# Performance work log

Measured on AMD Instinct MI355X. Metric: run time of the kernel, lower is better.

Reference implementation:

```python
"""One inference step (DEPTH layers) of a hybrid decoder: parallel short-gated-conv and
sliding-window GQA-with-sinks (ALiBi) branches, Griffin-style sigmoid-gated merge,
DeepNorm post-LayerNorm.

Inputs:
  x_prompt   (BATCH, SEQ, D_MODEL)          new sequences, positions 0..SEQ-1
  x_sample   (DEC_BATCH, DEC_SEQ, D_MODEL)   new tokens at positions PAST_LEN..PAST_LEN+DEC_SEQ-1
  cache_k    (DEPTH, DEC_BATCH, WINDOW, N_KV_HEADS, HEAD_DIM)  keys of positions PAST_LEN-WINDOW..PAST_LEN-1
  cache_v    (DEPTH, DEC_BATCH, WINDOW, N_KV_HEADS, HEAD_DIM)  values, same positions
  state_conv (DEPTH, DEC_BATCH, CONV_W-1, D_CONV)              last CONV_W-1 conv-input rows
  weights (leading DEPTH axis): w_in, conv_w, attn_sinks, w_conv_out, w_attn_out, w_out, ln_g, ln_b

Returns (y_prompt, y_sample, k_prompt, v_prompt, conv_prompt, k_sample, v_sample, conv_sample):
  y_prompt    (BATCH, SEQ, D_MODEL)
  y_sample    (DEC_BATCH, DEC_SEQ, D_MODEL)
  k_prompt    (DEPTH, BATCH, WINDOW, N_KV_HEADS, HEAD_DIM)      last WINDOW key rows of each prompt
  v_prompt    (DEPTH, BATCH, WINDOW, N_KV_HEADS, HEAD_DIM)
  conv_prompt (DEPTH, BATCH, CONV_W-1, D_CONV)
  k_sample    (DEPTH, DEC_BATCH, WINDOW, N_KV_HEADS, HEAD_DIM)  updated window buffers
  v_sample    (DEPTH, DEC_BATCH, WINDOW, N_KV_HEADS, HEAD_DIM)
  conv_sample (DEPTH, DEC_BATCH, CONV_W-1, D_CONV)
"""
import jax, jax.numpy as jnp
from jax import lax
import numpy as np

D_MODEL = 2048
BATCH = 8
SEQ = 2048
DEPTH = 1
DEC_BATCH = 128
DEC_SEQ = 8

D_CONV = D_MODEL // 2
CONV_W = 3
HEAD_DIM = 64
D_ATTN = D_MODEL // 2
N_HEADS = D_ATTN // HEAD_DIM
N_KV_HEADS = N_HEADS // 4
GROUP = N_HEADS // N_KV_HEADS
D_KV = N_KV_HEADS * HEAD_DIM
WINDOW = 128
BLOCK = WINDOW
LN_EPS = 1e-5
ALPHA = (2 * DEPTH) ** 0.25
BETA = (8 * DEPTH) ** -0.25
NEG = -1e30
SPLIT_SIZES = (D_CONV, D_CONV, D_CONV, D_CONV, D_ATTN, D_KV, D_KV, D_ATTN, D_MODEL, D_MODEL)
D_IN_TOTAL = sum(SPLIT_SIZES)
SPLIT_OFFSETS = tuple(int(o) for o in np.cumsum(SPLIT_SIZES)[:-1])


def layer_norm(x, g, b):
    xf = x.astype(jnp.float32)
    mu = jnp.mean(xf, axis=-1, keepdims=True)
    var = jnp.mean(jnp.square(xf - mu), axis=-1, keepdims=True)
    y = (xf - mu) * lax.rsqrt(var + LN_EPS) * g.astype(jnp.float32) + b.astype(jnp.float32)
    return y.astype(x.dtype)


def alibi_slopes():
    h = jnp.arange(1, N_HEADS + 1, dtype=jnp.float32)
    return (2.0 ** (-8.0 * h / N_HEADS)).reshape(N_KV_HEADS, GROUP)


def short_conv(u, prev, conv_w):
    L = u.shape[1]
    u_pad = jnp.concatenate([prev.astype(u.dtype), u], axis=1)
    y = conv_w[0] * u_pad[:, 0:L]
    for tap in range(1, CONV_W):
        y = y + conv_w[tap] * u_pad[:, tap:tap + L]
    return y, u_pad[:, -(CONV_W - 1):]


def sink_window_attend(q, k, v, delta, valid, sinks):
    s = jnp.einsum('...qkgd,...skd->...kgqs', q.astype(jnp.float32), k.astype(jnp.float32)) * (HEAD_DIM ** -0.5)
    s = s - alibi_slopes()[:, :, None, None] * delta
    s = jnp.where(valid, s, NEG)
    sink = sinks.astype(jnp.float32).reshape(N_KV_HEADS, GROUP)[:, :, None, None]
    m = jnp.maximum(jnp.max(s, axis=-1, keepdims=True), sink)
    p = jnp.exp(s - m)
    denom = jnp.sum(p, axis=-1, keepdims=True) + jnp.exp(sink - m)
    o = jnp.einsum('...kgqs,...skd->...qkgd', p / denom, v.astype(jnp.float32))
    return o.astype(q.dtype)


def prompt_window_attention(q, k, v, sinks):
    b, L = q.shape[0], q.shape[1]
    nb = L // BLOCK
    qb = q.reshape(b, nb, BLOCK, N_KV_HEADS, GROUP, HEAD_DIM)
    kb = k.reshape(b, nb, BLOCK, N_KV_HEADS, HEAD_DIM)
    vb = v.reshape(b, nb, BLOCK, N_KV_HEADS, HEAD_DIM)

    def band(t):
        prev = jnp.concatenate([jnp.zeros_like(t[:, :1]), t[:, :-1]], axis=1)
        return jnp.concatenate([prev, t], axis=2)

    i = jnp.arange(BLOCK)[:, None]
    j = jnp.arange(2 * BLOCK)[None, :]
    delta = BLOCK + i - j
    blk = jnp.arange(nb)[:, None, None]
    valid = (delta >= 0) & (delta <= WINDOW) & ((blk > 0) | (j >= BLOCK))
    o = sink_window_attend(qb, band(kb), band(vb), delta.astype(jnp.float32),
                           valid[:, None, None], sinks)
    return o.reshape(b, L, D_ATTN), k[:, -WINDOW:], v[:, -WINDOW:]


def sample_window_attention(q, k, v, sinks, cache_k, cache_v):
    b, lq = q.shape[0], q.shape[1]
    k_all = jnp.concatenate([cache_k.astype(k.dtype), k], axis=1)
    v_all = jnp.concatenate([cache_v.astype(v.dtype), v], axis=1)
    i = jnp.arange(lq)[:, None]
    j = jnp.arange(WINDOW + lq)[None, :]
    delta = WINDOW + i - j
    valid = (delta >= 0) & (delta <= WINDOW)
    o = sink_window_attend(q, k_all, v_all, delta.astype(jnp.float32), valid, sinks)
    return o.reshape(b, lq, D_ATTN), k_all[:, -WINDOW:], v_all[:, -WINDOW:]


def hybrid_layer(x, conv_prev, attend_fn, w_in, conv_w, w_conv_out, w_attn_out, w_out, ln_g, ln_b):
    bsz, L, _ = x.shape
    proj = jnp.einsum('bld,de->ble', x, w_in)
    gb, gc, h, z_c, q, k, v, z_a, gate_c, gate_a = jnp.split(proj, SPLIT_OFFSETS, axis=-1)
    conv_out, conv_state = short_conv(gc * h, conv_prev, conv_w)
    y_c = jax.nn.silu(z_c) * gb * conv_out
    q = q.reshape(bsz, L, N_KV_HEADS, GROUP, HEAD_DIM)
    k = k.reshape(bsz, L, N_KV_HEADS, HEAD_DIM)
    v = v.reshape(bsz, L, N_KV_HEADS, HEAD_DIM)
    o, k_state, v_state = attend_fn(q, k, v)
    y_a = jax.nn.silu(z_a) * o
    merged = (jax.nn.sigmoid(gate_c) * jnp.einsum('blc,cd->bld', y_c, w_conv_out)
              + jax.nn.sigmoid(gate_a) * jnp.einsum('bla,ad->bld', y_a, w_attn_out))
    out = jnp.einsum('bld,de->ble', merged, w_out)
    y = layer_norm(ALPHA * x + out, ln_g, ln_b)
    return y, k_state, v_state, conv_state


def setup_inputs(seed: int = 0) -> dict:
    key = jax.random.key(seed)
    ks = jax.random.split(key, 16)
    f32 = jnp.float32
    col_scale = jnp.asarray(np.concatenate([
        np.full(D_CONV, 1.0), np.full(D_CONV, 1.0), np.full(D_CONV, BETA), np.full(D_CONV, 1.0),
        np.full(D_ATTN, 1.0), np.full(D_KV, 1.0), np.full(D_KV, BETA), np.full(D_ATTN, 1.0),
        np.full(D_MODEL, 1.0), np.full(D_MODEL, 1.0)]).astype(np.float32))
    x_prompt = jax.random.normal(ks[0], (BATCH, SEQ, D_MODEL), f32)
    x_sample = jax.random.normal(ks[1], (DEC_BATCH, DEC_SEQ, D_MODEL), f32)
    cache_k = jax.random.normal(ks[2], (DEPTH, DEC_BATCH, WINDOW, N_KV_HEADS, HEAD_DIM), f32)
    cache_v = jax.random.normal(ks[3], (DEPTH, DEC_BATCH, WINDOW, N_KV_HEADS, HEAD_DIM), f32) * BETA
    state_conv = jax.random.normal(ks[4], (DEPTH, DEC_BATCH, CONV_W - 1, D_CONV), f32) * BETA
    w_in = jax.random.normal(ks[5], (DEPTH, D_MODEL, D_IN_TOTAL), f32) * (D_MODEL ** -0.5) * col_scale
    conv_w = jax.random.normal(ks[6], (DEPTH, CONV_W, D_CONV), f32) * (CONV_W ** -0.5)
    attn_sinks = jax.random.normal(ks[7], (DEPTH, N_HEADS), f32) * 0.5
    w_conv_out = jax.random.normal(ks[8], (DEPTH, D_CONV, D_MODEL), f32) * (D_CONV ** -0.5) * BETA
    w_attn_out = jax.random.normal(ks[9], (DEPTH, D_ATTN, D_MODEL), f32) * (D_ATTN ** -0.5) * BETA
    w_out = jax.random.normal(ks[10], (DEPTH, D_MODEL, D_MODEL), f32) * (D_MODEL ** -0.5) * BETA
    ln_g = 1.0 + 0.02 * jax.random.normal(ks[11], (DEPTH, D_MODEL), f32)
    ln_b = 0.02 * jax.random.normal(ks[12], (DEPTH, D_MODEL), f32)
    return {"x_prompt": x_prompt, "x_sample": x_sample, "cache_k": cache_k, "cache_v": cache_v,
            "state_conv": state_conv, "w_in": w_in, "conv_w": conv_w, "attn_sinks": attn_sinks,
            "w_conv_out": w_conv_out, "w_attn_out": w_attn_out, "w_out": w_out,
            "ln_g": ln_g, "ln_b": ln_b}


def reference(x_prompt, x_sample, cache_k, cache_v, state_conv, w_in, conv_w, attn_sinks,
              w_conv_out, w_attn_out, w_out, ln_g, ln_b):
    xp, xs = x_prompt, x_sample
    kp_l, vp_l, cp_l, ks_l, vs_l, cs_l = [], [], [], [], [], []
    for l in range(DEPTH):
        sinks = attn_sinks[l]
        conv_zero = jnp.zeros((xp.shape[0], CONV_W - 1, D_CONV), xp.dtype)
        xp, kp, vp, cp = hybrid_layer(
            xp, conv_zero,
            lambda q, k, v, s_=sinks: prompt_window_attention(q, k, v, s_),
            w_in[l], conv_w[l], w_conv_out[l], w_attn_out[l], w_out[l], ln_g[l], ln_b[l])
        ck, cv = cache_k[l], cache_v[l]
        xs, k_s, v_s, c_s = hybrid_layer(
            xs, state_conv[l],
            lambda q, k, v, s_=sinks, ck_=ck, cv_=cv: sample_window_attention(q, k, v, s_, ck_, cv_),
            w_in[l], conv_w[l], w_conv_out[l], w_attn_out[l], w_out[l], ln_g[l], ln_b[l])
        kp_l.append(kp); vp_l.append(vp); cp_l.append(cp)
        ks_l.append(k_s); vs_l.append(v_s); cs_l.append(c_s)
    k_prompt = jnp.stack(kp_l)
    v_prompt = jnp.stack(vp_l)
    conv_prompt = jnp.stack(cp_l)
    k_sample = jnp.stack(ks_l)
    v_sample = jnp.stack(vs_l)
    conv_sample = jnp.stack(cs_l)
    return (xp, xs, k_prompt, v_prompt, conv_prompt, k_sample, v_sample, conv_sample)
```

## Files before the change

### kernel.hip

```cpp
#include <hip/hip_runtime.h>
#include <hip/hip_cooperative_groups.h>
#include <cstdio>
#include <cstdint>
namespace cg = cooperative_groups;

#define LAS __attribute__((address_space(3)))
typedef unsigned short bf16_t;
typedef short bf16x8 __attribute__((ext_vector_type(8)));
typedef short s16x4 __attribute__((ext_vector_type(4)));
typedef float f32x4 __attribute__((ext_vector_type(4)));
typedef float f32x16 __attribute__((ext_vector_type(16)));
typedef unsigned u32x4 __attribute__((ext_vector_type(4)));
typedef unsigned u32x2 __attribute__((ext_vector_type(2)));
typedef int i32x4 __attribute__((ext_vector_type(4)));
typedef int i32x8 __attribute__((ext_vector_type(8)));

constexpr int DM = 2048, MP = 16384, MS = 1024, MT = MP + MS, NIN = 10752, SEQ = 2048;
constexpr float LOG2E = 1.4426950408889634f;
constexpr float QSCALE = 0.125f * LOG2E;
constexpr float ALPHA = 1.189207115002721f;
constexpr float LN_EPS = 1e-5f;
constexpr float WSC = 64.f, MSC = 16.f, XSC = 8.f, YCSC = 8.f, YASC = 16.f;
constexpr size_t O_Y = 0, O_KP = (size_t)MT * DM, O_VP = O_KP + 8 * 128 * 256, O_CP = O_VP + 8 * 128 * 256, O_KS = O_CP + 8 * 2 * 1024,
                 O_VS = O_KS + (size_t)128 * 128 * 256, O_CS = O_VS + (size_t)128 * 128 * 256, O_END = O_CS + 128 * 2 * 1024;
// ... 186 lines not shown
#pragma unroll
            for (int ai = 0; ai < 2; ++ai)
#pragma unroll
                for (int m = 0; m < 4; ++m) {
                    const int row = row0 + ai * 128 + m * 16;
#pragma unroll
                    for (int bj = 0; bj < 2; ++bj) {
                        const int ch = pn * 128 + bj * 64 + wc * 16 + fq * 4;
                        const f32x4 uu = acc[ai][bj][m][0] * acc[ai][bj][m][1];
                        u32x2 wu_; wu_.x = cvt_pk_bf16(uu[0], uu[1]); wu_.y = cvt_pk_bf16(uu[2], uu[3]);
                        *(u32x2*)(U + (size_t)row * 1024 + ch) = wu_;
                        if (row < MP) { const int t = row & (SEQ - 1); if (t >= SEQ - 2) *(f32x4*)(out + O_CP + (size_t)((row >> 11) * 2 + (t - (SEQ - 2))) * 1024 + ch) = uu; }
                        else { const int r2 = row - MP, i = r2 & 7; if (i >= 6) *(f32x4*)(out + O_CS + (size_t)((r2 >> 3) * 2 + (i - 6)) * 1024 + ch) = uu; }
                    }
                }
        } else {
            bf16_t* dst = (pn == 8) ? Kb : Vb;
            const size_t op = (pn == 8) ? O_KP : O_VP, os = (pn == 8) ? O_KS : O_VS;
            const int col0 = wc * 32 + 8 * fq;
#pragma unroll
            for (int ai = 0; ai < 2; ++ai)
#pragma unroll
                for (int m = 0; m < 4; ++m) {
                    const int row = row0 + ai * 128 + m * 16; float* dp = nullptr;
                    if (row < MP) { const int t = row & (SEQ - 1); if (t >= SEQ - 128) dp = out + op + (size_t)((row >> 11) * 128 + (t - (SEQ - 128))) * 256; }
                    else { const int r2 = row - MP; dp = out + os + (size_t)((r2 >> 3) * 128 + 120 + (r2 & 7)) * 256; }
#pragma unroll
                    for (int bj = 0; bj < 2; ++bj) {
                        const f32x4 v0 = acc[ai][bj][m][0], v1 = acc[ai][bj][m][1];
                        u32x4 w; w.x = cvt_pk_bf16(v0[0], v0[1]); w.y = cvt_pk_bf16(v0[2], v0[3]); w.z = cvt_pk_bf16(v1[0], v1[1]); w.w = cvt_pk_bf16(v1[2], v1[3]);
                        *(u32x4*)(dst + (size_t)row * 256 + col0 + bj * 128) = w;
                        if (dp) { float* p = dp + bj * 128 + col0; *(f32x4*)p = v0; *(f32x4*)(p + 4) = v1; }
                    }
                }
        }
    }
};
struct Epi1f {
    static constexpr bool MID = false;
    static constexpr bool PERM = true;
    unsigned char* ws; bf16_t* S;
    __device__ __forceinline__ void operator()(const f32x4 (&acc)[2][2][4][2], const pg8::Unit& u, int wr, int wc, int fr, int fq) const {
        const int row0 = u.pm * 256 + wr * 64 + fr, pn = u.pn;
        constexpr float US = 1.0f / (XSC * WSC);
        if (pn < 8) {
#pragma unroll
            for (int ai = 0; ai < 2; ++ai)
#pragma unroll
                for (int m = 0; m < 4; ++m) {
                    const int row = row0 + ai * 128 + m * 16;
#pragma unroll
                    for (int bj = 0; bj < 2; ++bj) {
                        const int ch = pn * 128 + bj * 64 + wc * 16 + fq * 4;
                        const f32x4 gz = acc[ai][bj][m][0] * acc[ai][bj][m][1] * (US * US); f32x4 sv;
#pragma unroll
                        for (int e = 0; e < 4; ++e) sv[e] = gz[e] * __builtin_amdgcn_rcpf(1.0f + __builtin_amdgcn_exp2f(acc[ai][bj][m][1][e] * (-US * LOG2E)));
                        u32x2 w_; w_.x = cvt_pk_bf16(sv[0], sv[1]); w_.y = cvt_pk_bf16(sv[2], sv[3]);
                        *(u32x2*)(S + (size_t)row * 1024 + ch) = w_;
                    }
                }
        } else {
            if (pn >= 32) {
                if (pn < 40) {
#pragma unroll
                    for (int ai = 0; ai < 2; ++ai)
#pragma unroll
                        for (int m = 0; m < 4; ++m) {
                            const int row = row0 + ai * 128 + m * 16;
#pragma unroll
                            for (int bj = 0; bj < 2; ++bj) {
                                const int ch = (pn - 32) * 128 + bj * 64 + wc * 16 + fq * 4;
                                const f32x4 uu = acc[ai][bj][m][0] * acc[ai][bj][m][1] * (US * US);
                                u32x2 wu_; wu_.x = cvt_pk_bf16(uu[0], uu[1]); wu_.y = cvt_pk_bf16(uu[2], uu[3]);
                                *(u32x2*)((bf16_t*)(ws + W_U) + (size_t)row * 1024 + ch) = wu_;
                            }
                        }
                } else {
                    bf16_t* dst = (bf16_t*)(ws + (pn == 40 ? W_K : W_V));
#pragma unroll
                    for (int ai = 0; ai < 2; ++ai)
#pragma unroll
                        for (int m = 0; m < 4; ++m) {
                            bf16_t* rowp = dst + (size_t)(row0 + ai * 128 + m * 16) * 256 + wc * 32 + 8 * fq;
#pragma unroll
                            for (int bj = 0; bj < 2; ++bj) {
                                const f32x4 v0 = acc[ai][bj][m][0] * US, v1 = acc[ai][bj][m][1] * US;
                                u32x4 w; w.x = cvt_pk_bf16(v0[0], v0[1]); w.y = cvt_pk_bf16(v0[2], v0[3]); w.z = cvt_pk_bf16(v1[0], v1[1]); w.w = cvt_pk_bf16(v1[2], v1[3]);
                                *(u32x4*)(rowp + bj * 128) = w;
                            }
                        }
                }
                return;
            }
            if (pn >= 16) {
#pragma unroll
                for (int ai = 0; ai < 2; ++ai)
#pragma unroll
                    for (int m = 0; m < 4; ++m) {
                        const int row = row0 + ai * 128 + m * 16;
#pragma unroll
                        for (int bj = 0; bj < 2; ++bj) {
                            const int col = (pn - 16) * 128 + bj * 64 + wc * 16 + fq * 4;
                            f32x4 rr, sa;
#pragma unroll
                            for (int e = 0; e < 4; ++e) {
                                const float ec = __builtin_amdgcn_exp2f(acc[ai][bj][m][0][e] * (-US * LOG2E)), ea = fminf(__builtin_amdgcn_exp2f(acc[ai][bj][m][1][e] * (-US * LOG2E)), 1.152921504606847e18f);
                                sa[e] = __builtin_amdgcn_rcpf(1.0f + ea); rr[e] = ((YASC / YCSC) + (YASC / YCSC) * ea) * __builtin_amdgcn_rcpf(1.0f + ec);
                            }
                            u32x2 w1, w2; w1.x = cvt_pk_bf16(rr[0], rr[1]); w1.y = cvt_pk_bf16(rr[2], rr[3]); w2.x = cvt_pk_bf16(sa[0], sa[1]); w2.y = cvt_pk_bf16(sa[2], sa[3]);
                            *(u32x2*)((bf16_t*)(ws + W_GC) + (size_t)row * 2048 + col) = w1; *(u32x2*)((bf16_t*)(ws + W_GA) + (size_t)row * 2048 + col) = w2;
                        }
                    }
                return;
            }
            unsigned long long doff; int ld, colt, act; float scale = US;
            if (pn < 12) { doff = W_Q; ld = 1024; colt = (pn - 8) * 256; act = 0; scale = QSCALE * US; }
            else { doff = W_ZA; ld = 1024; colt = (pn - 12) * 256; act = 1; }
            bf16_t* dst = (bf16_t*)(ws + doff);
            const int col0 = colt + wc * 32 + 8 * fq;
#pragma unroll
            for (int ai = 0; ai < 2; ++ai)
#pragma unroll
                for (int m = 0; m < 4; ++m) {
                    bf16_t* rowp = dst + (size_t)(row0 + ai * 128 + m * 16) * ld + col0;
#pragma unroll
                    for (int bj = 0; bj < 2; ++bj) {
                        float v[8];
#pragma unroll
                        for (int e = 0; e < 4; ++e) { v[e] = acc[ai][bj][m][0][e] * scale; v[4 + e] = acc[ai][bj][m][1][e] * scale; }
                        if (act != 0) {
#pragma unroll
                            for (int e = 0; e < 4; ++e) { v[e] *= __builtin_amdgcn_rcpf(1.0f + __builtin_amdgcn_exp2f(acc[ai][bj][m][0][e] * (-US * LOG2E))); v[4 + e] *= __builtin_amdgcn_rcpf(1.0f + __builtin_amdgcn_exp2f(acc[ai][bj][m][1][e] * (-US * LOG2E))); }
                        }
                        u32x4 w; w.x = cvt_pk_bf16(v[0], v[1]); w.y = cvt_pk_bf16(v[2], v[3]); w.z = cvt_pk_bf16(v[4], v[5]); w.w = cvt_pk_bf16(v[6], v[7]);
                        *(u32x4*)(rowp + bj * 128) = w;
                    }
                }
        }
    }
};
struct Epi2 {
    static constexpr bool PERM = true, MID = true;
    const bf16_t *R, *SA; unsigned char* MG;
    __device__ __forceinline__ void mid(f32x4 (&acc)[2][2][4][2], const pg8::Unit& u, int wr, int wc, int fr, int fq) const {
        const int row0 = u.pm * 256 + wr * 64 + fr, col0 = u.pn * 256 + wc * 32 + 8 * fq;
#pragma unroll
        for (int ai = 0; ai < 2; ++ai)
#pragma unroll
            for (int m = 0; m < 4; ++m) {
                const size_t ro = (size_t)(row0 + ai * 128 + m * 16) * 2048 + col0;
#pragma unroll
                for (int bj = 0; bj < 2; ++bj) {
                    const u32x4 gw = *(const u32x4*)(R + ro + bj * 128);
                    acc[ai][bj][m][0][0] *= bf_lo(gw.x); acc[ai][bj][m][0][1] *= bf_hi(gw.x); acc[ai][bj][m][0][2] *= bf_lo(gw.y); acc[ai][bj][m][0][3] *= bf_hi(gw.y);
                    acc[ai][bj][m][1][0] *= bf_lo(gw.z); acc[ai][bj][m][1][1] *= bf_hi(gw.z); acc[ai][bj][m][1][2] *= bf_lo(gw.w); acc[ai][bj][m][1][3] *= bf_hi(gw.w);
                }
            }
    }
    __device__ __forceinline__ void operator()(f32x4 (&acc)[2][2][4][2], const pg8::Unit& u, int wr, int wc, int fr, int fq) const {
        if (u.z == 0) { mid(acc, u, wr, wc, fr, fq); return; }
        const int row0 = u.pm * 256 + wr * 64 + fr, col0 = u.pn * 256 + wc * 32 + 8 * fq;
        constexpr float us = MSC / (YASC * WSC);
#pragma unroll
        for (int ai = 0; ai < 2; ++ai) {
            u32x4 gws[4][2];
#pragma unroll
            for (int m = 0; m < 4; ++m)
#pragma unroll
                for (int bj = 0; bj < 2; ++bj) gws[m][bj] = *(const u32x4*)(SA + (size_t)(row0 + ai * 128 + m * 16) * 2048 + col0 + bj * 128);
#pragma unroll
            for (int m = 0; m < 4; ++m) {
                const size_t ro = (size_t)(row0 + ai * 128 + m * 16) * 2048 + col0;
#pragma unroll
                for (int bj = 0; bj < 2; ++bj) {
                    const u32x4 gw = gws[m][bj];
                    f32x4 v0 = acc[ai][bj][m][0] * us, v1 = acc[ai][bj][m][1] * us;
                    v0[0] *= bf_lo(gw.x); v0[1] *= bf_hi(gw.x); v0[2] *= bf_lo(gw.y); v0[3] *= bf_hi(gw.y);
                    v1[0] *= bf_lo(gw.z); v1[1] *= bf_hi(gw.z); v1[2] *= bf_lo(gw.w); v1[3] *= bf_hi(gw.w);
                    u32x2 w; w.x = pk4_fp8(v0[0], v0[1], v0[2], v0[3]); w.y = pk4_fp8(v1[0], v1[1], v1[2], v1[3]);
                    *(u32x2*)(MG + ro + bj * 128) = w;
                }
            }
        }
    }
};
// ... 55 lines not shown
}

__device__ __forceinline__ int crow(int r, int hi) { return (r & 3) + 8 * (r >> 2) + 4 * hi; }
template <bool SAMPLE>
__device__ __forceinline__ void attn_sub(const bf16_t* __restrict__ Qb, const bf16_t* __restrict__ ZA, unsigned char* __restrict__ YA, const float* __restrict__ sinks,
                                         LAS const unsigned char* kbase, int krow0, LAS const unsigned char* vbase, int vrowb, int vcol0,
                                         int rowbase, int headbase, int i0, bool firstblk, int lane, LAS unsigned char* oscr) {
    const int q = lane & 31, hi = lane >> 5;
    const int head = SAMPLE ? headbase + (q >> 3) : headbase;
    const int qi = SAMPLE ? (q & 7) : i0 + q;
    const size_t qoff = SAMPLE ? (size_t)(rowbase + (q & 7)) * 1024 + head * 64 : (size_t)(rowbase + q) * 1024 + head * 64;
    const float sl2 = __builtin_amdgcn_exp2f(-0.5f * (float)(head + 1)) * LOG2E;
    const float sink2 = sinks[head] * LOG2E;
    bf16x8 qf[4];
#pragma unroll
    for (int ks = 0; ks < 4; ++ks) qf[ks] = *(const bf16x8*)(Qb + qoff + ks * 16 + hi * 8);
    const int qrel = SAMPLE ? (q & 7) : q, th = qrel - 4 * hi;
    const float nb = -sl2 * (float)(128 + th);
    f32x16 s[5];
#pragma unroll
    for (int T = 0; T < 5; ++T) {
#pragma unroll
        for (int r = 0; r < 16; ++r) s[T][r] = sl2 * (float)(32 * T + (r & 3) + 8 * (r >> 2)) + nb;
        const int krow = krow0 + 32 * T + q;
        LAS const unsigned char* kp = kbase + krow * 128;
#pragma unroll
        for (int ks = 0; ks < 4; ++ks) {
            const bf16x8 kf = *(LAS const bf16x8*)(kp + (((2 * ks + hi) ^ (krow & 7)) * 16));
            s[T] = __builtin_amdgcn_mfma_f32_32x32x16_bf16(kf, qf[ks], s[T], 0, 0, 0);
        }
    }
    float mx = sink2;
#pragma unroll
    for (int T = 0; T < 5; ++T) {
        const bool dead = firstblk && (i0 + 32 * T < 128);
#pragma unroll
        for (int r = 0; r < 16; ++r) {
            const int cr = (r & 3) + 8 * (r >> 2);
            bool valid = !dead;
            if (T == 0) valid = valid && (cr >= th);
            if (T == 4) valid = valid && (cr <= th);
            const float v = valid ? s[T][r] : -1e30f;
            s[T][r] = v; mx = fmaxf(mx, v);
        }
        __builtin_amdgcn_sched_barrier(0);
    }
    mx = fmaxf(mx, __shfl_xor(mx, 32));
    float sum = 0.f;
#pragma unroll
    for (int T = 0; T < 5; ++T)
#pragma unroll
        for (int r = 0; r < 16; ++r) { const float p = __builtin_amdgcn_exp2f(s[T][r] - mx); s[T][r] = p; sum += p; }
    sum += __shfl_xor(sum, 32);
    const float inv = __builtin_amdgcn_rcpf(sum + __builtin_amdgcn_exp2f(sink2 - mx));
    f32x16 o[2];
#pragma unroll
    for (int r = 0; r < 16; ++r) { o[0][r] = 0.f; o[1][r] = 0.f; }
#pragma unroll
    for (int T = 0; T < 5; ++T)
#pragma unroll
        for (int st = 0; st < 2; ++st) {
            u32x4 pw;
            pw.x = cvt_pk_bf16(s[T][8 * st + 0] * inv, s[T][8 * st + 1] * inv); pw.y = cvt_pk_bf16(s[T][8 * st + 2] * inv, s[T][8 * st + 3] * inv);
            pw.z = cvt_pk_bf16(s[T][8 * st + 4] * inv, s[T][8 * st + 5] * inv); pw.w = cvt_pk_bf16(s[T][8 * st + 6] * inv, s[T][8 * st + 7] * inv);
            const bf16x8 pf = __builtin_bit_cast(bf16x8, pw);
#pragma unroll
            for (int dt = 0; dt < 2; ++dt) {
                LAS const unsigned char* vp = vbase + (32 * dt + q) * vrowb + (vcol0 + 32 * T + 16 * st + 4 * hi) * 2;
                const s16x4 lo = *(LAS const s16x4*)vp, h4 = *(LAS const s16x4*)(vp + 16);
                const bf16x8 vf = (bf16x8){lo[0], lo[1], lo[2], lo[3], h4[0], h4[1], h4[2], h4[3]};
                o[dt] = __builtin_amdgcn_mfma_f32_32x32x16_bf16(pf, vf, o[dt], 0, 0, 0);
            }
        }
    {
        LAS float* osc = (LAS float*)oscr;
#pragma unroll
        for (int r = 0; r < 16; ++r) { const int qq = crow(r, hi); osc[qq * 68 + q] = o[0][r]; osc[qq * 68 + 32 + q] = o[1][r]; }
        asm volatile("s_waitcnt lgkmcnt(0)" ::: "memory");
        const int rq = lane >> 1, hf = lane & 1;
        const size_t orow = SAMPLE ? (size_t)(rowbase + (rq & 7)) : (size_t)(rowbase + rq);
        const size_t ocol = (SAMPLE ? (size_t)(headbase + (rq >> 3)) * 64 : (size_t)headbase * 64) + (size_t)hf * 32;
        const u32x4* zp = (const u32x4*)(ZA + orow * 1024 + ocol);
        u32x4 zw[4];
#pragma unroll
        for (int k = 0; k < 4; ++k) zw[k] = zp[k];
        unsigned w8[8];
#pragma unroll
        for (int k = 0; k < 8; ++k) {
            const f32x4 ov = *(LAS const f32x4*)(osc + rq * 68 + hf * 32 + 4 * k);
            const unsigned ga = zw[k >> 1][(k & 1) * 2], gb2 = zw[k >> 1][(k & 1) * 2 + 1];
            w8[k] = pk4_fp8(ov[0] * bf_lo(ga) * YASC, ov[1] * bf_hi(ga) * YASC, ov[2] * bf_lo(gb2) * YASC, ov[3] * bf_hi(gb2) * YASC);
        }
        u32x4* yp = (u32x4*)(YA + orow * 2048 + ocol);
        yp[0] = (u32x4){w8[0], w8[1], w8[2], w8[3]}; yp[1] = (u32x4){w8[4], w8[5], w8[6], w8[7]};
        asm volatile("s_waitcnt lgkmcnt(0)" ::: "memory");
    }
}

#define XB_TMO      128
#define XB_XCNT(j)  (256  + 64 * (j))
#define XB_XSUB(j)  (1280 + 64 * (j))
#define XB_XGEN(j)  (2304 + 64 * (j))
#define XB_TOP      3328
#define XB_TOPGEN   3392
#define XCD_BAR_WORDS 3456
#define XB_SPIN_CAP (1u << 18)
__device__ __forceinline__ unsigned xb_ld(unsigned* p)              { return __hip_atomic_load(p, __ATOMIC_RELAXED, __HIP_MEMORY_SCOPE_AGENT); }
// ... 74 lines not shown
        LAS float* scr = (LAS float*)(lds + wave * 16384);
        const int gw = c * 8 + wave, NGW = G * 8;
        constexpr int I1 = (DM / 64) * (NIN / 32), I2 = (1024 / 64) * (DM / 32), I3 = (DM / 64) * (DM / 32);
        const size_t n8 = (size_t)MT * DM / 8, n8p = (size_t)MP * DM / 8, stride = (size_t)G * 512;
        size_t i0 = (size_t)c * 512 + tid; int it = gw;
        for (;;) {
            const bool ht = it < I1 + 2 * I2 + I3;
            if (!ht && i0 >= n8) break;
            f32x4 v0[8], v1[8];
#pragma unroll
            for (int uu = 0; uu < 8; ++uu) { const size_t i = i0 + uu * stride;
                if (i < n8) { const float* src = (i < n8p) ? a.in[0] + i * 8 : a.in[1] + (i - n8p) * 8; v0[uu] = __builtin_nontemporal_load((const f32x4*)src); v1[uu] = __builtin_nontemporal_load((const f32x4*)(src + 4)); } }
            if (ht) {
                int r = it;
                if (r < I1) transpose_item<1>(a.in[5], DM, NIN, W1B, W18, DM, 0, scr, r, lane);
                else if ((r -= I1) < I2) transpose_item<0>(a.in[8], 1024, DM, nullptr, W2T, DM, 0, scr, r, lane);
                else if ((r -= I2) < I2) transpose_item<0>(a.in[9], 1024, DM, nullptr, W2T, DM, 1024, scr, r, lane);
                else transpose_item<0>(a.in[10], DM, DM, nullptr, W3T, DM, 0, scr, r - I2, lane);
                it += NGW;
            }
#pragma unroll
            for (int uu = 0; uu < 8; ++uu) { const size_t i = i0 + uu * stride;
                if (i < n8) {
                    u32x4 w; w.x = cvt_pk_bf16(v0[uu][0], v0[uu][1]); w.y = cvt_pk_bf16(v0[uu][2], v0[uu][3]); w.z = cvt_pk_bf16(v1[uu][0], v1[uu][1]); w.w = cvt_pk_bf16(v1[uu][2], v1[uu][3]);
                    { const int row = (int)(i >> 8); if (row >= MP || ((row >> 8) & 7) == 7) *(u32x4*)(XB + i * 8) = w; }
                    u32x2 w8; w8.x = pk4_fp8(v0[uu][0] * XSC, v0[uu][1] * XSC, v0[uu][2] * XSC, v0[uu][3] * XSC); w8.y = pk4_fp8(v1[uu][0] * XSC, v1[uu][1] * XSC, v1[uu][2] * XSC, v1[uu][3] * XSC);
                    *(u32x2*)(X8 + i * 8) = w8; } }
            i0 += 8 * stride;
        }
    }
    if (a.ws == nullptr) grid.sync();
    GRID_BAR();

    {
        {
            pg8::Gemm g{XB, W1B, MT, NB16, DM, 0, 0, DM}; pg8::CritOrder S{G, c};
            Epi1b E{Ub, Kb, Vb, out};
            pg8::gemm_phase<Epi1b, pg8::CritOrder, false>(lds, g, S, E);
        }
        {
            pg8::Gemm g{(const bf16_t*)X8, (const bf16_t*)W18, MT, NF8 + NB16, DM / 2, 0, 0, DM / 2}; pg8::F8Order S; S.so.init(MT, NF8, G, c); S.c0 = 120 % G;
            Epi1f E{ws, Sb};
            pg8::gemm_phase<Epi1f, pg8::F8Order, true>(lds, g, S, E);
        }
    }
    GRID_BAR();

    {
        u32x4 kr[4], vr[4];
#define ATT_STAGE_LOAD(UN) do { const int kvh_ = (UN) & 3, qb_ = ((UN) >> 2) & 15, b_ = (UN) >> 6, rowK0_ = b_ * SEQ + (qb_ - 1) * 128; \
        _Pragma("unroll") for (int it = 0; it < 4; ++it) { const int id = tid + 512 * it, j = id >> 3, cc = id & 7; \
            kr[it] = (u32x4){0u, 0u, 0u, 0u}; vr[it] = kr[it]; \
            if (qb_ > 0 || j >= 128) { kr[it] = *(const u32x4*)(Kb + (size_t)(rowK0_ + j) * 256 + kvh_ * 64 + cc * 8); vr[it] = *(const u32x4*)(Vb + (size_t)(rowK0_ + j) * 256 + kvh_ * 64 + cc * 8); } } } while (0)
        if (c < 512) ATT_STAGE_LOAD(c);
        const float* cw = a.in[6]; const float* st = a.in[4];
        const size_t NIT = (size_t)(MT / 4) * 128, NA = (G == 256) ? (NIT * 5 / 14) & ~(size_t)65535 : 0;
        const bool grpA = (G == 256) && c < 128;
        const size_t cbeg = grpA ? (size_t)c * 512 + tid : NA + (size_t)((G == 256) ? c - 128 : c) * 512 + tid, cend = grpA ? NA : NIT, cstr = (size_t)((G == 256) ? 128 : G) * 512;
        for (size_t it = cbeg; it < cend; it += cstr) {
            const int r0 = (int)(it >> 7) * 4, ch = (int)(it & 127) * 8;
            u32x4 uw[6], sw[4];
#pragma unroll
            for (int k = 0; k < 6; ++k) { const int rr = (r0 + k - 2 < 0) ? 0 : r0 + k - 2; uw[k] = *(const u32x4*)(Ub + (size_t)rr * 1024 + ch); }
#pragma unroll
            for (int k = 0; k < 4; ++k) sw[k] = *(const u32x4*)(Sb + (size_t)(r0 + k) * 1024 + ch);
            float w0[8], w1[8], w2[8];
#pragma unroll
            for (int h4 = 0; h4 < 2; ++h4) { const f32x4 a0 = *(const f32x4*)(cw + ch + 4 * h4), a1 = *(const f32x4*)(cw + 1024 + ch + 4 * h4), a2 = *(const f32x4*)(cw + 2048 + ch + 4 * h4);
#pragma unroll
                for (int e = 0; e < 4; ++e) { w0[4 * h4 + e] = a0[e]; w1[4 * h4 + e] = a1[e]; w2[4 * h4 + e] = a2[e]; } }
#pragma unroll
            for (int k = 0; k < 4; ++k) {
                const int row = r0 + k;
                float u0[8], u1[8], u2[8], sv[8];
#define UNP(dst, SRC_) do { const u32x4 q_ = (SRC_); dst[0] = bf_lo(q_[0]); dst[1] = bf_hi(q_[0]); dst[2] = bf_lo(q_[1]); dst[3] = bf_hi(q_[1]); dst[4] = bf_lo(q_[2]); dst[5] = bf_hi(q_[2]); dst[6] = bf_lo(q_[3]); dst[7] = bf_hi(q_[3]); } while (0)
                UNP(u0, uw[k]); UNP(u1, uw[k + 1]); UNP(u2, uw[k + 2]); UNP(sv, sw[k]);
#undef UNP
                int t; const float* sp = nullptr;
                if (row < MP) t = row & (SEQ - 1); else { const int r2 = row - MP; t = r2 & 7; sp = st + (size_t)(r2 >> 3) * 2048 + ch; }
                if (t < 1) {
#pragma unroll
                    for (int e = 0; e < 8; ++e) u1[e] = sp ? sp[1024 + e] : 0.f;
                }
                if (t < 2) {
#pragma unroll
                    for (int e = 0; e < 8; ++e) u0[e] = sp ? sp[t * 1024 + e] : 0.f;
                }
                float y[8];
#pragma unroll
                for (int e = 0; e < 8; ++e) y[e] = sv[e] * (w0[e] * u0[e] + w1[e] * u1[e] + w2[e] * u2[e]);
                u32x2 w; w.x = pk4_fp8(y[0] * YCSC, y[1] * YCSC, y[2] * YCSC, y[3] * YCSC); w.y = pk4_fp8(y[4] * YCSC, y[5] * YCSC, y[6] * YCSC, y[7] * YCSC);
                *(u32x2*)(YC + (size_t)row * 2048 + ch) = w;
            }
        }
        const float* sinks = a.in[7];
        LAS unsigned char* ldsV = lds + 32768;
        for (int un = c; un < 512; un += G) {
            const int kvh = un & 3, qb = (un >> 2) & 15, b = un >> 6;
            __syncthreads();
#pragma unroll
            for (int it = 0; it < 4; ++it) {
                const int id = tid + 512 * it, j = id >> 3, cc = id & 7;
                const u32x4 kv = kr[it], vv = vr[it];
                *(LAS u32x4*)(lds + j * 128 + ((cc ^ (j & 7)) * 16)) = kv;
                LAS unsigned short* vt = (LAS unsigned short*)(ldsV + (cc * 8) * 520 + j * 2);
                vt[0 * 260] = (unsigned short)(vv.x & 0xffffu); vt[1 * 260] = (unsigned short)(vv.x >> 16); vt[2 * 260] = (unsigned short)(vv.y & 0xffffu); vt[3 * 260] = (unsigned short)(vv.y >> 16);
                vt[4 * 260] = (unsigned short)(vv.z & 0xffffu); vt[5 * 260] = (unsigned short)(vv.z >> 16); vt[6 * 260] = (unsigned short)(vv.w & 0xffffu); vt[7 * 260] = (unsigned short)(vv.w >> 16);
            }
            if (un + G < 512) ATT_STAGE_LOAD(un + G);
            __syncthreads();
            if (wave >= 4) __builtin_amdgcn_s_sleep(31);
#pragma unroll 1
            for (int sbi = 0; sbi < 2; ++sbi) {
                const int sb = wave + 8 * sbi, gq = sb >> 2, i0 = (sb & 3) * 32;
                attn_sub<false>(Qb, ZA, YA, sinks, lds, i0, ldsV, 520, i0, b * SEQ + qb * 128 + i0, kvh * 4 + gq, i0, qb == 0, lane, lds + 66048 + wave * 8704);
            }
        }
#undef ATT_STAGE_LOAD
        for (int b = c; b < 128; b += G) {
            __syncthreads();
            {
                const int kvh = wave & 3;
                LAS unsigned char* kl = lds + kvh * 35088; LAS unsigned char* vl = kl + 17408;
                if (wave < 4 && lane < 4) *(LAS u32x4*)(vl + 64 * 272 + lane * 16) = (u32x4){0u, 0u, 0u, 0u};
                const float* ck = a.in[2]; const float* cv = a.in[3];
#pragma unroll 1
                for (int itb = (wave >> 2) * 8; itb < (wave >> 2) * 8 + 8; itb += 4) {
                    f32x4 k0s[4], k1s[4], v0s[4], v1s[4];
#pragma unroll
                    for (int u4 = 0; u4 < 4; ++u4) {
                        const int id = lane + 64 * (itb + u4), j = id >> 3, cc = id & 7;
                        const size_t so = ((size_t)(b * 128 + j) * 4 + kvh) * 64 + cc * 8;
                        k0s[u4] = *(const f32x4*)(ck + so); k1s[u4] = *(const f32x4*)(ck + so + 4); v0s[u4] = *(const f32x4*)(cv + so); v1s[u4] = *(const f32x4*)(cv + so + 4);
                    }
#pragma unroll
                    for (int u4 = 0; u4 < 4; ++u4) {
                        const int id = lane + 64 * (itb + u4), j = id >> 3, cc = id & 7;
                        const f32x4 k0 = k0s[u4], k1 = k1s[u4], v0 = v0s[u4], v1 = v1s[u4];
                        if (j >= 8) { const size_t dof = ((size_t)(b * 128 + j - 8) * 4 + kvh) * 64 + cc * 8;
                            *(f32x4*)(out + O_KS + dof) = k0; *(f32x4*)(out + O_KS + dof + 4) = k1; *(f32x4*)(out + O_VS + dof) = v0; *(f32x4*)(out + O_VS + dof + 4) = v1; }
                        u32x4 kw; kw.x = cvt_pk_bf16(k0[0], k0[1]); kw.y = cvt_pk_bf16(k0[2], k0[3]); kw.z = cvt_pk_bf16(k1[0], k1[1]); kw.w = cvt_pk_bf16(k1[2], k1[3]);
                        *(LAS u32x4*)(kl + j * 128 + ((cc ^ (j & 7)) * 16)) = kw;
                        const unsigned a0 = cvt_pk_bf16(v0[0], v0[1]), a1 = cvt_pk_bf16(v0[2], v0[3]), a2 = cvt_pk_bf16(v1[0], v1[1]), a3 = cvt_pk_bf16(v1[2], v1[3]);
                        LAS unsigned short* vt = (LAS unsigned short*)(vl + (cc * 8) * 272 + j * 2);
                        vt[0 * 136] = (unsigned short)(a0 & 0xffffu); vt[1 * 136] = (unsigned short)(a0 >> 16); vt[2 * 136] = (unsigned short)(a1 & 0xffffu); vt[3 * 136] = (unsigned short)(a1 >> 16);
                        vt[4 * 136] = (unsigned short)(a2 & 0xffffu); vt[5 * 136] = (unsigned short)(a2 >> 16); vt[6 * 136] = (unsigned short)(a3 & 0xffffu); vt[7 * 136] = (unsigned short)(a3 >> 16);
                    }
                }
                __syncthreads();
                if (wave < 4) {
                    const int jn = lane >> 3, cc = lane & 7, j = 128 + jn;
                    const u32x4 kv = *(const u32x4*)(Kb + (size_t)(MP + b * 8 + jn) * 256 + kvh * 64 + cc * 8), vv = *(const u32x4*)(Vb + (size_t)(MP + b * 8 + jn) * 256 + kvh * 64 + cc * 8);
                    *(LAS u32x4*)(kl + j * 128 + ((cc ^ (j & 7)) * 16)) = kv;
                    LAS unsigned short* vt = (LAS unsigned short*)(vl + (cc * 8) * 272 + j * 2);
                    vt[0 * 136] = (unsigned short)(vv.x & 0xffffu); vt[1 * 136] = (unsigned short)(vv.x >> 16); vt[2 * 136] = (unsigned short)(vv.y & 0xffffu); vt[3 * 136] = (unsigned short)(vv.y >> 16);
                    vt[4 * 136] = (unsigned short)(vv.z & 0xffffu); vt[5 * 136] = (unsigned short)(vv.z >> 16); vt[6 * 136] = (unsigned short)(vv.w & 0xffffu); vt[7 * 136] = (unsigned short)(vv.w >> 16);
                asm volatile("s_waitcnt lgkmcnt(0)" ::: "memory");
                attn_sub<true>(Qb, ZA, YA, sinks, kl, 0, vl, 272, 0, MP + b * 8, kvh * 4, 0, false, lane, kl + 128);
                }
            }
        }
        __syncthreads();
    }
    GRID_BAR();

    {
        pg8::Gemm g{(const bf16_t*)YC, (const bf16_t*)W2T, MT, DM, 512, 1024, 1024, DM / 2}; pg8::PairOrder S; S.so.init(MT, DM, G, c);
        Epi2 E{GC, GA, MG};
        pg8::gemm_phase<Epi2, pg8::PairOrder, true>(lds, g, S, E);
    }
    GRID_BAR();

    {
        pg8::Gemm g{(const bf16_t*)MG, (const bf16_t*)W3T, MT, DM, DM / 2, 0, 0, DM / 2}; pg8::StaticOrder S; S.init(MT, DM, G, c);
        Epi3 E{Sb};
        pg8::gemm_phase<Epi3, pg8::StaticOrder, true>(lds, g, S, E);
    }
    GRID_BAR();

    {
        f32x4 gg[8], bb[8];
#pragma unroll
        for (int j = 0; j < 8; ++j) { gg[j] = ((const f32x4*)a.in[11])[lane + 64 * j]; bb[j] = ((const f32x4*)a.in[12])[lane + 64 * j]; }
        for (int row = c * 8 + wave; row < MT; row += G * 8) {
            f32x4* zr = (f32x4*)(out + O_Y + (size_t)row * DM) + lane;
            const f32x4* xr = (const f32x4*)((row < MP) ? a.in[0] + (size_t)row * DM : a.in[1] + (size_t)(row - MP) * DM) + lane;
            const u32x2* orw = (const u32x2*)(Sb + (size_t)row * DM) + lane;
            f32x4 v[8]; float s = 0.f;
#pragma unroll
            for (int j = 0; j < 8; ++j) { const f32x4 xv = __builtin_nontemporal_load(xr + 64 * j); const u32x2 ow = orw[64 * j];
                v[j][0] = xv[0] * ALPHA + bf_lo(ow.x); v[j][1] = xv[1] * ALPHA + bf_hi(ow.x); v[j][2] = xv[2] * ALPHA + bf_lo(ow.y); v[j][3] = xv[3] * ALPHA + bf_hi(ow.y);
                s += (v[j][0] + v[j][1]) + (v[j][2] + v[j][3]); }
#pragma unroll
            for (int o = 1; o < 64; o <<= 1) s += __shfl_xor(s, o);
            const float mean = s * (1.f / DM); float s2 = 0.f;
#pragma unroll
            for (int j = 0; j < 8; ++j) { v[j] = v[j] - mean; s2 += (v[j][0] * v[j][0] + v[j][1] * v[j][1]) + (v[j][2] * v[j][2] + v[j][3] * v[j][3]); }
#pragma unroll
            for (int o = 1; o < 64; o <<= 1) s2 += __shfl_xor(s2, o);
            const float rstd = 1.0f / sqrtf(s2 * (1.f / DM) + LN_EPS);
#pragma unroll
            for (int j = 0; j < 8; ++j) __builtin_nontemporal_store(v[j] * rstd * gg[j] + bb[j], zr + 64 * j);
        }
    }
}

extern "C" void kernel_launch(void* const* d_in, const int* in_sizes, int n_in, void* d_out, int out_size, void* d_ws, size_t ws_size, hipStream_t stream) {
    static int grid_blocks = 0;
    if (grid_blocks == 0) {
        if (n_in != 13 || (size_t)out_size != O_END || ws_size < W_END) { fprintf(stderr, "kernel_launch: unexpected shapes (n_in %d, out %d, ws %zu)\n", n_in, out_size, ws_size); grid_blocks = -1; return; }
        int dev = 0, cus = 0, per_cu = 0;
        hipGetDevice(&dev);
        hipDeviceGetAttribute(&cus, hipDeviceAttributeMultiprocessorCount, dev);
        if (hipFuncSetAttribute((const void*)hybrid_fwd, hipFuncAttributeMaxDynamicSharedMemorySize, LDS_BYTES) != hipSuccess) { fprintf(stderr, "kernel_launch: hipFuncSetAttribute failed\n"); grid_blocks = -1; return; }
// ... 13 lines not shown
```

Measured before the change: 756.6 us.

## Stagger conv and attention order across alternating blocks to overlap memory and compute

Even-indexed blocks keep the old order (conv pass, then prompt and sample attention). Odd-indexed blocks now run attention first and the short-conv elementwise pass afterwards. The goal is for the bandwidth-bound conv sweep on some CUs to overlap the MFMA-bound attention on others, instead of every block hitting the same bottleneck at the same time. The SiLU epilogues are rewritten with a sigm helper, and the softmax normaliser uses a true division instead of rcpf. This duplicates a large block of code and adds a little extra cost for the exact division.

```diff
diff --git a/kernel.hip b/kernel.hip
--- a/kernel.hip
+++ b/kernel.hip
@@ -262,9 +262,9 @@
 #pragma unroll
                     for (int bj = 0; bj < 2; ++bj) {
                         const int ch = pn * 128 + bj * 64 + wc * 16 + fq * 4;
-                        const f32x4 gz = acc[ai][bj][m][0] * acc[ai][bj][m][1] * (US * US); f32x4 sv;
-#pragma unroll
-                        for (int e = 0; e < 4; ++e) sv[e] = gz[e] * __builtin_amdgcn_rcpf(1.0f + __builtin_amdgcn_exp2f(acc[ai][bj][m][1][e] * (-US * LOG2E)));
+                        const f32x4 gb = acc[ai][bj][m][0] * US, zc = acc[ai][bj][m][1] * US; f32x4 sv;
+#pragma unroll
+                        for (int e = 0; e < 4; ++e) sv[e] = zc[e] * sigm(zc[e]) * gb[e];
                         u32x2 w_; w_.x = cvt_pk_bf16(sv[0], sv[1]); w_.y = cvt_pk_bf16(sv[2], sv[3]);
                         *(u32x2*)(S + (size_t)row * 1024 + ch) = w_;
                     }
@@ -340,7 +340,7 @@
                         for (int e = 0; e < 4; ++e) { v[e] = acc[ai][bj][m][0][e] * scale; v[4 + e] = acc[ai][bj][m][1][e] * scale; }
                         if (act != 0) {
 #pragma unroll
-                            for (int e = 0; e < 4; ++e) { v[e] *= __builtin_amdgcn_rcpf(1.0f + __builtin_amdgcn_exp2f(acc[ai][bj][m][0][e] * (-US * LOG2E))); v[4 + e] *= __builtin_amdgcn_rcpf(1.0f + __builtin_amdgcn_exp2f(acc[ai][bj][m][1][e] * (-US * LOG2E))); }
+                            for (int e = 0; e < 8; ++e) v[e] = v[e] * sigm(v[e]);
                         }
                         u32x4 w; w.x = cvt_pk_bf16(v[0], v[1]); w.y = cvt_pk_bf16(v[2], v[3]); w.z = cvt_pk_bf16(v[4], v[5]); w.w = cvt_pk_bf16(v[6], v[7]);
                         *(u32x4*)(rowp + bj * 128) = w;
@@ -502,7 +502,7 @@
 #pragma unroll
         for (int r = 0; r < 16; ++r) { const float p = __builtin_amdgcn_exp2f(s[T][r] - mx); s[T][r] = p; sum += p; }
     sum += __shfl_xor(sum, 32);
-    const float inv = __builtin_amdgcn_rcpf(sum + __builtin_amdgcn_exp2f(sink2 - mx));
+    const float inv = 1.0f / (sum + __builtin_amdgcn_exp2f(sink2 - mx));
     f32x16 o[2];
 #pragma unroll
     for (int r = 0; r < 16; ++r) { o[0][r] = 0.f; o[1][r] = 0.f; }
@@ -683,6 +683,7 @@
         _Pragma("unroll") for (int it = 0; it < 4; ++it) { const int id = tid + 512 * it, j = id >> 3, cc = id & 7; \
             kr[it] = (u32x4){0u, 0u, 0u, 0u}; vr[it] = kr[it]; \
             if (qb_ > 0 || j >= 128) { kr[it] = *(const u32x4*)(Kb + (size_t)(rowK0_ + j) * 256 + kvh_ * 64 + cc * 8); vr[it] = *(const u32x4*)(Vb + (size_t)(rowK0_ + j) * 256 + kvh_ * 64 + cc * 8); } } } while (0)
+        if ((c & 1) == 0) {
         if (c < 512) ATT_STAGE_LOAD(c);
         const float* cw = a.in[6]; const float* st = a.in[4];
         const size_t NIT = (size_t)(MT / 4) * 128, NA = (G == 256) ? (NIT * 5 / 14) & ~(size_t)65535 : 0;
@@ -747,7 +748,6 @@
                 attn_sub<false>(Qb, ZA, YA, sinks, lds, i0, ldsV, 520, i0, b * SEQ + qb * 128 + i0, kvh * 4 + gq, i0, qb == 0, lane, lds + 66048 + wave * 8704);
             }
         }
-#undef ATT_STAGE_LOAD
         for (int b = c; b < 128; b += G) {
             __syncthreads();
             {
@@ -791,6 +791,116 @@
                 }
             }
         }
+        } else {
+        if (c < 512) ATT_STAGE_LOAD(c);
+        const float* sinks = a.in[7];
+        LAS unsigned char* ldsV = lds + 32768;
+        for (int un = c; un < 512; un += G) {
+            const int kvh = un & 3, qb = (un >> 2) & 15, b = un >> 6;
+            __syncthreads();
+#pragma unroll
+            for (int it = 0; it < 4; ++it) {
+                const int id = tid + 512 * it, j = id >> 3, cc = id & 7;
+                const u32x4 kv = kr[it], vv = vr[it];
+                *(LAS u32x4*)(lds + j * 128 + ((cc ^ (j & 7)) * 16)) = kv;
+                LAS unsigned short* vt = (LAS unsigned short*)(ldsV + (cc * 8) * 520 + j * 2);
+                vt[0 * 260] = (unsigned short)(vv.x & 0xffffu); vt[1 * 260] = (unsigned short)(vv.x >> 16); vt[2 * 260] = (unsigned short)(vv.y & 0xffffu); vt[3 * 260] = (unsigned short)(vv.y >> 16);
+                vt[4 * 260] = (unsigned short)(vv.z & 0xffffu); vt[5 * 260] = (unsigned short)(vv.z >> 16); vt[6 * 260] = (unsigned short)(vv.w & 0xffffu); vt[7 * 260] = (unsigned short)(vv.w >> 16);
+            }
+            if (un + G < 512) ATT_STAGE_LOAD(un + G);
+            __syncthreads();
+            if (wave >= 4) __builtin_amdgcn_s_sleep(31);
+#pragma unroll 1
+            for (int sbi = 0; sbi < 2; ++sbi) {
+                const int sb = wave + 8 * sbi, gq = sb >> 2, i0 = (sb & 3) * 32;
+                attn_sub<false>(Qb, ZA, YA, sinks, lds, i0, ldsV, 520, i0, b * SEQ + qb * 128 + i0, kvh * 4 + gq, i0, qb == 0, lane, lds + 66048 + wave * 8704);
+            }
+        }
+        for (int b = c; b < 128; b += G) {
+            __syncthreads();
+            {
+                const int kvh = wave & 3;
+                LAS unsigned char* kl = lds + kvh * 35088; LAS unsigned char* vl = kl + 17408;
+                if (wave < 4 && lane < 4) *(LAS u32x4*)(vl + 64 * 272 + lane * 16) = (u32x4){0u, 0u, 0u, 0u};
+                const float* ck = a.in[2]; const float* cv = a.in[3];
+#pragma unroll 1
+                for (int itb = (wave >> 2) * 8; itb < (wave >> 2) * 8 + 8; itb += 4) {
+                    f32x4 k0s[4], k1s[4], v0s[4], v1s[4];
+#pragma unroll
+                    for (int u4 = 0; u4 < 4; ++u4) {
+                        const int id = lane + 64 * (itb + u4), j = id >> 3, cc = id & 7;
+                        const size_t so = ((size_t)(b * 128 + j) * 4 + kvh) * 64 + cc * 8;
+                        k0s[u4] = *(const f32x4*)(ck + so); k1s[u4] = *(const f32x4*)(ck + so + 4); v0s[u4] = *(const f32x4*)(cv + so); v1s[u4] = *(const f32x4*)(cv + so + 4);
+                    }
+#pragma unroll
+                    for (int u4 = 0; u4 < 4; ++u4) {
+                        const int id = lane + 64 * (itb + u4), j = id >> 3, cc = id & 7;
+                        const f32x4 k0 = k0s[u4], k1 = k1s[u4], v0 = v0s[u4], v1 = v1s[u4];
+                        if (j >= 8) { const size_t dof = ((size_t)(b * 128 + j - 8) * 4 + kvh) * 64 + cc * 8;
+                            *(f32x4*)(out + O_KS + dof) = k0; *(f32x4*)(out + O_KS + dof + 4) = k1; *(f32x4*)(out + O_VS + dof) = v0; *(f32x4*)(out + O_VS + dof + 4) = v1; }
+                        u32x4 kw; kw.x = cvt_pk_bf16(k0[0], k0[1]); kw.y = cvt_pk_bf16(k0[2], k0[3]); kw.z = cvt_pk_bf16(k1[0], k1[1]); kw.w = cvt_pk_bf16(k1[2], k1[3]);
+                        *(LAS u32x4*)(kl + j * 128 + ((cc ^ (j & 7)) * 16)) = kw;
+                        const unsigned a0 = cvt_pk_bf16(v0[0], v0[1]), a1 = cvt_pk_bf16(v0[2], v0[3]), a2 = cvt_pk_bf16(v1[0], v1[1]), a3 = cvt_pk_bf16(v1[2], v1[3]);
+                        LAS unsigned short* vt = (LAS unsigned short*)(vl + (cc * 8) * 272 + j * 2);
+                        vt[0 * 136] = (unsigned short)(a0 & 0xffffu); vt[1 * 136] = (unsigned short)(a0 >> 16); vt[2 * 136] = (unsigned short)(a1 & 0xffffu); vt[3 * 136] = (unsigned short)(a1 >> 16);
+                        vt[4 * 136] = (unsigned short)(a2 & 0xffffu); vt[5 * 136] = (unsigned short)(a2 >> 16); vt[6 * 136] = (unsigned short)(a3 & 0xffffu); vt[7 * 136] = (unsigned short)(a3 >> 16);
+                    }
+                }
+                __syncthreads();
+                if (wave < 4) {
+                    const int jn = lane >> 3, cc = lane & 7, j = 128 + jn;
+                    const u32x4 kv = *(const u32x4*)(Kb + (size_t)(MP + b * 8 + jn) * 256 + kvh * 64 + cc * 8), vv = *(const u32x4*)(Vb + (size_t)(MP + b * 8 + jn) * 256 + kvh * 64 + cc * 8);
+                    *(LAS u32x4*)(kl + j * 128 + ((cc ^ (j & 7)) * 16)) = kv;
+                    LAS unsigned short* vt = (LAS unsigned short*)(vl + (cc * 8) * 272 + j * 2);
+                    vt[0 * 136] = (unsigned short)(vv.x & 0xffffu); vt[1 * 136] = (unsigned short)(vv.x >> 16); vt[2 * 136] = (unsigned short)(vv.y & 0xffffu); vt[3 * 136] = (unsigned short)(vv.y >> 16);
+                    vt[4 * 136] = (unsigned short)(vv.z & 0xffffu); vt[5 * 136] = (unsigned short)(vv.z >> 16); vt[6 * 136] = (unsigned short)(vv.w & 0xffffu); vt[7 * 136] = (unsigned short)(vv.w >> 16);
+                asm volatile("s_waitcnt lgkmcnt(0)" ::: "memory");
+                attn_sub<true>(Qb, ZA, YA, sinks, kl, 0, vl, 272, 0, MP + b * 8, kvh * 4, 0, false, lane, kl + 128);
+                }
+            }
+        }
+        const float* cw = a.in[6]; const float* st = a.in[4];
+        const size_t NIT = (size_t)(MT / 4) * 128, NA = (G == 256) ? (NIT * 5 / 14) & ~(size_t)65535 : 0;
+        const bool grpA = (G == 256) && c < 128;
+        const size_t cbeg = grpA ? (size_t)c * 512 + tid : NA + (size_t)((G == 256) ? c - 128 : c) * 512 + tid, cend = grpA ? NA : NIT, cstr = (size_t)((G == 256) ? 128 : G) * 512;
+        for (size_t it = cbeg; it < cend; it += cstr) {
+            const int r0 = (int)(it >> 7) * 4, ch = (int)(it & 127) * 8;
+            u32x4 uw[6], sw[4];
+#pragma unroll
+            for (int k = 0; k < 6; ++k) { const int rr = (r0 + k - 2 < 0) ? 0 : r0 + k - 2; uw[k] = *(const u32x4*)(Ub + (size_t)rr * 1024 + ch); }
+#pragma unroll
+            for (int k = 0; k < 4; ++k) sw[k] = *(const u32x4*)(Sb + (size_t)(r0 + k) * 1024 + ch);
+            float w0[8], w1[8], w2[8];
+#pragma unroll
+            for (int h4 = 0; h4 < 2; ++h4) { const f32x4 a0 = *(const f32x4*)(cw + ch + 4 * h4), a1 = *(const f32x4*)(cw + 1024 + ch + 4 * h4), a2 = *(const f32x4*)(cw + 2048 + ch + 4 * h4);
+#pragma unroll
+                for (int e = 0; e < 4; ++e) { w0[4 * h4 + e] = a0[e]; w1[4 * h4 + e] = a1[e]; w2[4 * h4 + e] = a2[e]; } }
+#pragma unroll
+            for (int k = 0; k < 4; ++k) {
+                const int row = r0 + k;
+                float u0[8], u1[8], u2[8], sv[8];
+#define UNP(dst, SRC_) do { const u32x4 q_ = (SRC_); dst[0] = bf_lo(q_[0]); dst[1] = bf_hi(q_[0]); dst[2] = bf_lo(q_[1]); dst[3] = bf_hi(q_[1]); dst[4] = bf_lo(q_[2]); dst[5] = bf_hi(q_[2]); dst[6] = bf_lo(q_[3]); dst[7] = bf_hi(q_[3]); } while (0)
+                UNP(u0, uw[k]); UNP(u1, uw[k + 1]); UNP(u2, uw[k + 2]); UNP(sv, sw[k]);
+#undef UNP
+                int t; const float* sp = nullptr;
+                if (row < MP) t = row & (SEQ - 1); else { const int r2 = row - MP; t = r2 & 7; sp = st + (size_t)(r2 >> 3) * 2048 + ch; }
+                if (t < 1) {
+#pragma unroll
+                    for (int e = 0; e < 8; ++e) u1[e] = sp ? sp[1024 + e] : 0.f;
+                }
+                if (t < 2) {
+#pragma unroll
+                    for (int e = 0; e < 8; ++e) u0[e] = sp ? sp[t * 1024 + e] : 0.f;
+                }
+                float y[8];
+#pragma unroll
+                for (int e = 0; e < 8; ++e) y[e] = sv[e] * (w0[e] * u0[e] + w1[e] * u1[e] + w2[e] * u2[e]);
+                u32x2 w; w.x = pk4_fp8(y[0] * YCSC, y[1] * YCSC, y[2] * YCSC, y[3] * YCSC); w.y = pk4_fp8(y[4] * YCSC, y[5] * YCSC, y[6] * YCSC, y[7] * YCSC);
+                *(u32x2*)(YC + (size_t)row * 2048 + ch) = w;
+            }
+        }
+        }
+#undef ATT_STAGE_LOAD
         __syncthreads();
     }
     GRID_BAR();
```

After: 746.5 us (median of 2 runs). Within noise of the previous version (-1.3%).
